# Kernel tuning notes

Hardware: AMD Instinct MI355X
Metric: run time of the kernel (lower is better)

The kernel has to match this reference:

```python
"""Hybrid bidirectional encoder trunk (DEPTH post-norm DeepNorm layers) applied with the same
weights to two request groups.

Inputs : x_prompt (BATCH, SEQ, D_MODEL), x_sample (DEC_BATCH, DEC_SEQ, D_MODEL), per-layer weights
         stacked along a leading DEPTH axis.
Outputs: (y_prompt (BATCH, SEQ, D_MODEL), y_sample (DEC_BATCH, DEC_SEQ, D_MODEL)).

Each layer:
  h   = x @ W_in                       single combined projection, columns split among head groups
  A   = 2-D neighbourhood attention    (4 heads, window min(8,ROWS) x 16, clamped, learned 2-D rel. bias)
  B   = grouped-query attention        (8 q heads / 2 kv heads, RMS-normed q,k, 2-D axial rotary)
  C   = chunked spatial gating (gMLP)  (4 channel groups, u * (W_s LN(v) + b) over 128-token chunks)
  x   = LN1(alpha * x + concat(A,B,C) @ W_out)
  x   = LN2(alpha * x + ExpertChoiceSwiGLU(x))
"""
import jax, jax.numpy as jnp
from jax import lax
import numpy as np

D_MODEL = 1024
BATCH = 4
SEQ = 4096
DEPTH = 4
DEC_BATCH = 16
DEC_SEQ = 4096

GRID_W = 64
HEAD_DIM = D_MODEL // 16
NA_HEADS = 4
NA_KH_MAX = 8
NA_KW = 16
GQA_HEADS = 8
GQA_KV_HEADS = 2
Q_BLOCK = 128
ROPE_THETA = 10000.0
SG_GROUPS = 4
SG_CHUNK = 128
NA_WIDTH = NA_HEADS * HEAD_DIM
GQA_WIDTH = GQA_HEADS * HEAD_DIM
KV_WIDTH = GQA_KV_HEADS * HEAD_DIM
SG_WIDTH = SG_GROUPS * HEAD_DIM
D_MIX = NA_WIDTH + GQA_WIDTH + SG_WIDTH
D_IN = 3 * NA_WIDTH + GQA_WIDTH + 2 * KV_WIDTH + 2 * SG_WIDTH
N_EXPERTS = 16
CAPACITY_FACTOR = 2
D_EXPERT = 2048
LN_EPS = 1e-5
QK_EPS = 1e-6
DN_ALPHA = (2 * DEPTH) ** 0.25
DN_BETA = (8 * DEPTH) ** -0.25


def layer_norm(x, g, b):
    xf = x.astype(jnp.float32)
    mu = jnp.mean(xf, -1, keepdims=True)
    var = jnp.mean(jnp.square(xf - mu), -1, keepdims=True)
    return ((xf - mu) * lax.rsqrt(var + LN_EPS) * g + b).astype(x.dtype)


def rms_norm(x, g):
    xf = x.astype(jnp.float32)
    return (xf * lax.rsqrt(jnp.mean(xf * xf, -1, keepdims=True) + QK_EPS) * g).astype(x.dtype)


def axial_rope_angles(S):
    t = jnp.arange(S)
    row = (t // GRID_W).astype(jnp.float32)
    col = (t % GRID_W).astype(jnp.float32)
    n_freq = HEAD_DIM // 4
    inv = ROPE_THETA ** (-jnp.arange(n_freq, dtype=jnp.float32) / n_freq)
    ang = jnp.concatenate([row[:, None] * inv, col[:, None] * inv], -1)
    return jnp.cos(ang), jnp.sin(ang)


def apply_rope(x, cos, sin):
    xf = x.astype(jnp.float32).reshape(*x.shape[:-1], HEAD_DIM // 2, 2)
    x0, x1 = xf[..., 0], xf[..., 1]
    c = cos[None, :, None, :]
    s = sin[None, :, None, :]
    out = jnp.stack([x0 * c - x1 * s, x0 * s + x1 * c], -1)
    return out.reshape(x.shape).astype(x.dtype)


def neighbourhood_attention(q, k, v, rpb):
    B, S, H, dh = q.shape
    rows = S // GRID_W
    kh = min(NA_KH_MAX, rows)
    qg = q.reshape(B, rows, GRID_W, H, dh)
    kg = k.reshape(B, rows, GRID_W, H, dh)
    vg = v.reshape(B, rows, GRID_W, H, dh)
    col = jnp.arange(GRID_W)
    col_start = jnp.clip(col - NA_KW // 2, 0, GRID_W - NA_KW)
    col_idx = col_start[:, None] + jnp.arange(NA_KW)[None, :]
    dcol = col_idx - col[:, None] + (NA_KW - 1)
    scale = HEAD_DIM ** -0.5

    def row_block(r):
        rs = jnp.clip(r - kh // 2, 0, rows - kh)
        qr = lax.dynamic_index_in_dim(qg, r, axis=1, keepdims=False)
        kb = lax.dynamic_slice_in_dim(kg, rs, kh, axis=1)
        vb = lax.dynamic_slice_in_dim(vg, rs, kh, axis=1)
        kn = kb[:, :, col_idx]
        vn = vb[:, :, col_idx]
        drow = rs + jnp.arange(kh) - r + (NA_KH_MAX - 1)
        bias = rpb[:, drow][:, :, dcol].transpose(0, 2, 1, 3)
        s = jnp.einsum('bwhd,biwjhd->bhwij', qr, kn,
                       preferred_element_type=jnp.float32) * scale + bias[None].astype(jnp.float32)
        p = jax.nn.softmax(s.reshape(B, H, GRID_W, kh * NA_KW), axis=-1)
        p = p.reshape(B, H, GRID_W, kh, NA_KW).astype(vn.dtype)
        return jnp.einsum('bhwij,biwjhd->bwhd', p, vn)

    o = lax.map(row_block, jnp.arange(rows))
    return jnp.moveaxis(o, 0, 1).reshape(B, S, H, dh)


def gqa_attention(q, k, v):
    B, S, H, dh = q.shape
    G = H // GQA_KV_HEADS
    nb = S // Q_BLOCK
    scale = HEAD_DIM ** -0.5
    qb = q.reshape(B, nb, Q_BLOCK, GQA_KV_HEADS, G, dh).transpose(1, 0, 2, 3, 4, 5)

    def block(qi):
        s = jnp.einsum('bqkgd,bskd->bkgqs', qi, k, preferred_element_type=jnp.float32) * scale
        p = jax.nn.softmax(s, axis=-1).astype(v.dtype)
        return jnp.einsum('bkgqs,bskd->bqkgd', p, v)

    o = lax.map(block, qb)
    return o.transpose(1, 0, 2, 3, 4, 5).reshape(B, S, H, dh)


def spatial_gating(u, v, w_s, b_s, g_v, b_v):
    B, S, G, c = v.shape
    vn = layer_norm(v, g_v, b_v)
    nc = S // SG_CHUNK
    vc = vn.reshape(B, nc, SG_CHUNK, G, c)
    mixed = jnp.einsum('gpq,bnqgc->bnpgc', w_s, vc) + b_s.T[None, None, :, :, None]
    return u * mixed.reshape(B, S, G, c)


def token_mixer(x, w_in, rpb, q_norm, k_norm, w_s, b_s, g_v, b_v, w_out, cos, sin):
    B, S, _ = x.shape
    h = x @ w_in
    sizes = (NA_WIDTH, NA_WIDTH, NA_WIDTH, GQA_WIDTH, KV_WIDTH, KV_WIDTH, SG_WIDTH, SG_WIDTH)
    points = [int(p) for p in np.cumsum(sizes)[:-1]]
    qa, ka, va, qb, kb, vb, uc, vc = jnp.split(h, points, axis=-1)

    def heads(t, n):
        return t.reshape(B, S, n, HEAD_DIM)

    ya = neighbourhood_attention(heads(qa, NA_HEADS), heads(ka, NA_HEADS), heads(va, NA_HEADS), rpb)
    qb = apply_rope(rms_norm(heads(qb, GQA_HEADS), q_norm), cos, sin)
    kb = apply_rope(rms_norm(heads(kb, GQA_KV_HEADS), k_norm), cos, sin)
    yb = gqa_attention(qb, kb, heads(vb, GQA_KV_HEADS))
    yc = spatial_gating(jax.nn.gelu(heads(uc, SG_GROUPS)), jax.nn.gelu(heads(vc, SG_GROUPS)),
                        w_s, b_s, g_v, b_v)
    y = jnp.concatenate([ya.reshape(B, S, NA_WIDTH), yb.reshape(B, S, GQA_WIDTH),
                         yc.reshape(B, S, SG_WIDTH)], axis=-1)
    return y @ w_out


def expert_choice_ffn(x, w_router, w_gate, w_up, w_down):
    B, S, D = x.shape
    n = B * S
    cap = CAPACITY_FACTOR * n // N_EXPERTS
    xt = x.reshape(n, D)
    aff = jax.nn.softmax((xt @ w_router).astype(jnp.float32), axis=-1)
    gate, idx = lax.top_k(aff.T, cap)
    xe = xt[idx]
    hid = jax.nn.silu(jnp.einsum('ecd,edf->ecf', xe, w_gate)) * jnp.einsum('ecd,edf->ecf', xe, w_up)
    ye = jnp.einsum('ecf,efd->ecd', hid, w_down) * gate[..., None].astype(x.dtype)
    out = jnp.zeros_like(xt).at[idx.reshape(-1)].add(ye.reshape(-1, D))
    return out.reshape(B, S, D)


def run_trunk(x, ln_in_g, ln_in_b, w_in, na_rpb, q_norm, k_norm, sg_w, sg_b, sg_ln_g, sg_ln_b,
              w_out, ln1_g, ln1_b, w_router, w_gate, w_up, w_down, ln2_g, ln2_b):
    S = x.shape[1]
    cos, sin = axial_rope_angles(S)
    x = layer_norm(x, ln_in_g, ln_in_b)
    for l in range(DEPTH):
        mix = token_mixer(x, w_in[l], na_rpb[l], q_norm[l], k_norm[l], sg_w[l], sg_b[l],
                          sg_ln_g[l], sg_ln_b[l], w_out[l], cos, sin)
        x = layer_norm(DN_ALPHA * x + mix, ln1_g[l], ln1_b[l])
        ffn = expert_choice_ffn(x, w_router[l], w_gate[l], w_up[l], w_down[l])
        x = layer_norm(DN_ALPHA * x + ffn, ln2_g[l], ln2_b[l])
    return x


def setup_inputs(seed: int = 0) -> dict:
    key = jax.random.key(seed)
    ks = jax.random.split(key, 21)
    f32 = jnp.float32

    def nrm(k, shape, scale):
        return jax.random.normal(k, shape, f32) * scale

    def gain(k, shape):
        return 1.0 + 0.02 * jax.random.normal(k, shape, f32)

    return {
        "x_prompt": nrm(ks[0], (BATCH, SEQ, D_MODEL), 1.0),
        "x_sample": nrm(ks[1], (DEC_BATCH, DEC_SEQ, D_MODEL), 1.0),
        "ln_in_g": gain(ks[2], (D_MODEL,)),
        "ln_in_b": nrm(ks[3], (D_MODEL,), 0.02),
        "w_in": nrm(ks[4], (DEPTH, D_MODEL, D_IN), D_MODEL ** -0.5),
        "na_rpb": nrm(ks[5], (DEPTH, NA_HEADS, 2 * NA_KH_MAX - 1, 2 * NA_KW - 1), 0.1),
        "q_norm": gain(ks[6], (DEPTH, HEAD_DIM)),
        "k_norm": gain(ks[7], (DEPTH, HEAD_DIM)),
        "sg_w": nrm(ks[8], (DEPTH, SG_GROUPS, SG_CHUNK, SG_CHUNK), SG_CHUNK ** -0.5),
        "sg_b": gain(ks[9], (DEPTH, SG_GROUPS, SG_CHUNK)),
        "sg_ln_g": gain(ks[10], (DEPTH, SG_GROUPS, HEAD_DIM)),
        "sg_ln_b": nrm(ks[11], (DEPTH, SG_GROUPS, HEAD_DIM), 0.02),
        "w_out": nrm(ks[12], (DEPTH, D_MIX, D_MODEL), DN_BETA * D_MIX ** -0.5),
        "ln1_g": gain(ks[13], (DEPTH, D_MODEL)),
        "ln1_b": nrm(ks[14], (DEPTH, D_MODEL), 0.02),
        "w_router": nrm(ks[15], (DEPTH, D_MODEL, N_EXPERTS), D_MODEL ** -0.5),
        "w_gate": nrm(ks[16], (DEPTH, N_EXPERTS, D_MODEL, D_EXPERT), D_MODEL ** -0.5),
        "w_up": nrm(ks[17], (DEPTH, N_EXPERTS, D_MODEL, D_EXPERT), D_MODEL ** -0.5),
        "w_down": nrm(ks[18], (DEPTH, N_EXPERTS, D_EXPERT, D_MODEL), DN_BETA * D_EXPERT ** -0.5),
        "ln2_g": gain(ks[19], (DEPTH, D_MODEL)),
        "ln2_b": nrm(ks[20], (DEPTH, D_MODEL), 0.02),
    }


def reference(x_prompt, x_sample, ln_in_g, ln_in_b, w_in, na_rpb, q_norm, k_norm, sg_w, sg_b,
              sg_ln_g, sg_ln_b, w_out, ln1_g, ln1_b, w_router, w_gate, w_up, w_down, ln2_g, ln2_b):
    y_prompt = run_trunk(x_prompt, ln_in_g, ln_in_b, w_in, na_rpb, q_norm, k_norm, sg_w, sg_b,
                         sg_ln_g, sg_ln_b, w_out, ln1_g, ln1_b, w_router, w_gate, w_up, w_down,
                         ln2_g, ln2_b)
    y_sample = run_trunk(x_sample, ln_in_g, ln_in_b, w_in, na_rpb, q_norm, k_norm, sg_w, sg_b,
                         sg_ln_g, sg_ln_b, w_out, ln1_g, ln1_b, w_router, w_gate, w_up, w_down,
                         ln2_g, ln2_b)
    return (y_prompt, y_sample)
```

## Files before the change

### kernel.hip

```cpp
#include <hip/hip_runtime.h>
#include <hip/hip_bf16.h>
#include <cstdio>
#include <cstdint>
#ifndef BAL_PROBE
#define BAL_PROBE 0
#endif
#ifndef BAL_PROBE_N
#define BAL_PROBE_N 0
#endif
#ifndef LN1_ROWS
#define LN1_ROWS 4
#endif
#ifndef GQA_MSUM
#define GQA_MSUM false
#endif
namespace pg8 {
#define PG8_LAS __attribute__((address_space(3)))
typedef unsigned short bf16_t;
typedef short bf16x8 __attribute__((ext_vector_type(8)));
typedef float f32x4 __attribute__((ext_vector_type(4)));
typedef unsigned u32x4 __attribute__((ext_vector_type(4)));
typedef int v4i_t __attribute__((ext_vector_type(4)));
typedef int v8i_t __attribute__((ext_vector_type(8)));
constexpr int BM = 256, BK = 64, HALF = 128, HTB = HALF * BK * 2  , STAGE_BYTES = 8 * HTB, NXCD = 8, WGM = 8;
// ... 910 lines not shown
#pragma unroll
    for (int r = 0; r < NR; ++r)
#pragma unroll
        for (int j = 0; j < 4; ++j) nx[r][j] = (u32x2){0u, 0u};
    if (m < TT) {
#pragma unroll
        for (int r = 0; r < NR; ++r)
#pragma unroll
            for (int j = 0; j < 4; ++j) nx[r][j] = *(const u32x2*)(X + (size_t)(m + r) * DM + 4 * lane + 256 * j); }
    for (; m < TT; m += NR * F.NGW) {
        f32x4 v[NR][4];
#pragma unroll
        for (int r = 0; r < NR; ++r)
#pragma unroll
            for (int j = 0; j < 4; ++j) v[r][j] = bf4(nx[r][j]);
        { const int mn = m + NR * F.NGW;
          if (mn < TT) {
#pragma unroll
            for (int r = 0; r < NR; ++r)
#pragma unroll
                for (int j = 0; j < 4; ++j) nx[r][j] = *(const u32x2*)(X + (size_t)(mn + r) * DM + 4 * lane + 256 * j); } }
        float mu[NR], rs[NR];
#pragma unroll
        for (int r = 0; r < NR; ++r) row_ln_stats(v[r], g, b, lane, mu[r], rs[r]);
        if (lane == 0) {
#pragma unroll
            for (int r = 0; r < NR; r += 2) { f32x4 st; st[0] = mu[r]; st[1] = rs[r]; st[2] = mu[r + 1]; st[3] = rs[r + 1]; *(f32x4*)(ST + (size_t)(m + r) * 2) = st; } }
#pragma unroll
        for (int r = 0; r < NR; ++r)
#pragma unroll
            for (int j = 0; j < 4; ++j) *(unsigned*)(XB8 + (size_t)(m + r) * DM + 4 * lane + 256 * j) = pk4_fp8(v[r][j][0], v[r][j][1], v[r][j][2], v[r][j][3]);
        float lg[NR][16];
#pragma unroll
        for (int e = 0; e < 16; ++e) { f32x4 a[NR];
#pragma unroll
            for (int r = 0; r < NR; ++r) a[r] = (f32x4){0.f, 0.f, 0.f, 0.f};
#pragma unroll
            for (int j = 0; j < 4; ++j) { const f32x4 w = *(const LAS f32x4*)(wl + e * DM + 4 * lane + 256 * j);
#pragma unroll
                for (int r = 0; r < NR; ++r) a[r] += v[r][j] * w; }
#pragma unroll
            for (int r = 0; r < NR; ++r) lg[r][e] = (a[r][0] + a[r][1]) + (a[r][2] + a[r][3]);
            if ((e & 3) == 3) asm volatile("" ::: "memory"); }
        float af[NR];
#pragma unroll
        for (int r = 0; r < NR; ++r) af[r] = router_reduce(lg[r], lane);
        if ((lane & 3) == 0) { const size_t off = (m < T_P) ? (size_t)e_mine * T_P + m : (size_t)16 * T_P + (size_t)e_mine * T_S + (m - T_P);
#pragma unroll
            for (int r = 0; r < NR; ++r) AFF[off + r] = af[r]; }
    }
    __syncthreads();
}

constexpr int TK_COPIES = 8, TK_STRIDE = 2048;
template <int NB>
__device__ __forceinline__ void bin_search(LAS unsigned* hist, LAS unsigned* wtot, LAS unsigned* res, unsigned remaining, int tid, int lane, int wave, unsigned& bin, unsigned& rem_out) {
    constexpr int BPT = NB / 512;
    unsigned hb[BPT]; unsigned own = 0;
#pragma unroll
    for (int k = 0; k < BPT; ++k) { unsigned a = 0;
#pragma unroll
        for (int c = 0; c < TK_COPIES; ++c) a += hist[c * TK_STRIDE + tid * BPT + k];
        hb[k] = a; own += a; }
    unsigned x = own;
#pragma unroll
    for (int o = 1; o < 64; o <<= 1) { const unsigned y = (unsigned)__builtin_amdgcn_ds_bpermute((lane + o) << 2, (int)x); if (lane + o < 64) x += y; }
    if (lane == 0) wtot[wave] = x;
    __syncthreads();
    unsigned above = 0;
#pragma unroll
    for (int w = 0; w < 8; ++w) above += (w > wave) ? wtot[w] : 0u;
    const unsigned suf_incl = x + above, suf_excl = suf_incl - own;
    if (suf_excl < remaining && remaining <= suf_incl) {
        unsigned c = suf_excl; bool done = false;
#pragma unroll
        for (int k = BPT - 1; k >= 0; --k) { if (!done && c + hb[k] >= remaining) { res[0] = (unsigned)(tid * BPT + k); res[1] = remaining - c; done = true; } c += hb[k]; }
    }
    __syncthreads();
    bin = res[0]; rem_out = res[1];
    __syncthreads();
}
template <int NPT>
__device__ __forceinline__ void topk_block(Frame& F, const unsigned* vals, int cap, int slotbase, int tokbase, int e, unsigned char* ws) {
    LAS unsigned* hist = (LAS unsigned*)F.lds; LAS unsigned* wtot = hist + TK_COPIES * TK_STRIDE; LAS unsigned* res = wtot + 16;
    const int base = F.wave * (NPT * 64) + F.lane;
    unsigned v[NPT];
#pragma unroll
    for (int j = 0; j < NPT; ++j) v[j] = vals[base + j * 64];
    LAS unsigned* hc = hist + (F.lane & 7) * TK_STRIDE;
    unsigned remaining = (unsigned)cap, prefix = 0, bin;
#define TK_ZERO() do { for (int i = F.tid; i < TK_COPIES * TK_STRIDE; i += 512) hist[i] = 0u; __syncthreads(); } while (0)
#define TK_ADD(idx) (void)__hip_atomic_fetch_add(&hc[(idx)], 1u, __ATOMIC_RELAXED, __HIP_MEMORY_SCOPE_WORKGROUP)
    TK_ZERO();
#pragma unroll
    for (int j = 0; j < NPT; ++j) { unsigned vv = v[j]; asm volatile("" : "+v"(vv) :: "memory"); TK_ADD(vv >> 21); }
    __syncthreads();
    bin_search<2048>(hist, wtot, res, remaining, F.tid, F.lane, F.wave, bin, remaining); prefix = bin;
    TK_ZERO();
#pragma unroll
    for (int j = 0; j < NPT; ++j) { unsigned vv = v[j]; asm volatile("" : "+v"(vv) :: "memory"); if ((vv >> 21) == prefix) TK_ADD((vv >> 10) & 2047u); }
    __syncthreads();
    bin_search<2048>(hist, wtot, res, remaining, F.tid, F.lane, F.wave, bin, remaining); prefix = (prefix << 11) | bin;
    TK_ZERO();
#pragma unroll
    for (int j = 0; j < NPT; ++j) { unsigned vv = v[j]; asm volatile("" : "+v"(vv) :: "memory"); if ((vv >> 10) == prefix) TK_ADD(vv & 1023u); }
    __syncthreads();
    bin_search<1024>(hist, wtot, res, remaining, F.tid, F.lane, F.wave, bin, remaining);
#undef TK_ZERO
#undef TK_ADD
    const unsigned thr = (prefix << 10) | bin, need_eq = remaining;
    unsigned cg = 0, ce = 0;
#pragma unroll
    for (int j = 0; j < NPT; ++j) { unsigned vv = v[j]; asm volatile("" : "+v"(vv)); cg += (unsigned)__popcll(__ballot(vv > thr)); ce += (unsigned)__popcll(__ballot(vv == thr)); asm volatile("" : "+v"(cg), "+v"(ce)); }
    if (F.lane == 0) { wtot[F.wave] = cg; wtot[8 + F.wave] = ce; }
    __syncthreads();
    unsigned run_gt = 0, run_eq = 0;
#pragma unroll
    for (int w = 0; w < 8; ++w) { run_gt += (w < F.wave) ? wtot[w] : 0u; run_eq += (w < F.wave) ? wtot[8 + w] : 0u; }
    int* IDX = (int*)(ws + WS_IDX); float* GATE = (float*)(ws + WS_GATE); int* SLOTOF = (int*)(ws + WS_SLOTOF);
    const unsigned long long ltmask = (1ull << F.lane) - 1ull;
#pragma unroll
    for (int j = 0; j < NPT; ++j) {
        unsigned vv = v[j]; asm volatile("" : "+v"(vv));
        const bool gt = vv > thr, eq = vv == thr;
        const unsigned long long bg = __ballot(gt), be = __ballot(eq);
        const unsigned gb = (unsigned)__popcll(bg & ltmask), eb = (unsigned)__popcll(be & ltmask);
        const unsigned eq_rank = run_eq + eb;
        const bool sel = gt || (eq && eq_rank < need_eq);
        const unsigned slot = run_gt + gb + (eq_rank < need_eq ? eq_rank : need_eq);
        const int tok = tokbase + base + j * 64;
        if (sel) { IDX[slotbase + slot] = tok; GATE[slotbase + slot] = __builtin_bit_cast(float, vv); }
        SLOTOF[(size_t)e * TT + tok] = sel ? (int)(slotbase + slot) : -1;
        run_gt += (unsigned)__popcll(bg); run_eq += (unsigned)__popcll(be); asm volatile("" : "+v"(run_gt), "+v"(run_eq));
    }
    __syncthreads();
}
__device__ __forceinline__ void topk_phase(Frame& F, unsigned char* ws) {
    if (blockIdx.x >= 32) return;
    const int g = blockIdx.x >> 4, e = blockIdx.x & 15;
    const unsigned* aff = (const unsigned*)(ws + WS_AFF);
    if (g == 0) topk_block<T_P / 512>(F, aff + (size_t)e * T_P, CAP_P, e * CAP_P, 0, e, ws);
    else        topk_block<T_S / 512>(F, aff + (size_t)16 * T_P + (size_t)e * T_S, CAP_S, ROWS_P + e * CAP_S, T_P, e, ws);
}

__device__ __forceinline__ void gather_phase(Frame& F, unsigned char* ws) {
    const int* IDX = (const int*)(ws + WS_IDX); const unsigned char* XB8 = ws + WS_XB8; unsigned char* XE = ws + WS_H;
    for (int r = F.gw; r < ROWS_E; r += F.NGW) { const int tok = IDX[r];
        *(u32x4*)(XE + (size_t)r * DM + 16 * F.lane) = *(const u32x4*)(XB8 + (size_t)tok * DM + 16 * F.lane); }
}

template <bool DRY> __device__ __forceinline__ void combine_phase(Frame& F, float* X, const bf16* SB, const float* g1, const float* b1, const float* g, const float* b, unsigned char* ws, bool last_layer) {
    const int* SLOTOF = (const int*)(ws + WS_SLOTOF); const unsigned char* YE = ws + WS_H; bf16* XB = (bf16*)(ws + (DRY ? WS_DUMMY + 16 * MiB : WS_XB)); float* Xo = DRY ? (float*)(ws + WS_DUMMY + 16 * MiB) : X;
    const int lane = F.lane;
    int m = 2 * F.gw;
    int so_n = (m < TT) ? SLOTOF[(size_t)(lane & 15) * TT + m + ((lane >> 4) & 1)] : -1;
    for (; m < TT; m += 2 * F.NGW) {
        const int so = so_n; const int mn = m + 2 * F.NGW;
        so_n = (mn < TT) ? SLOTOF[(size_t)(lane & 15) * TT + mn + ((lane >> 4) & 1)] : -1;
        f32x4 v0[4], v1[4];
#pragma unroll
        for (int j = 0; j < 4; ++j) { v0[j] = bf4(*(const u32x2*)(SB + (size_t)m * DM + 4 * lane + 256 * j)); v1[j] = bf4(*(const u32x2*)(SB + (size_t)(m + 1) * DM + 4 * lane + 256 * j)); }
        { const f32x4 st = *(const f32x4*)((const float*)(ws + WS_STATS) + (size_t)m * 2);
#pragma unroll
          for (int j = 0; j < 4; ++j) { const f32x4 gg = *(const f32x4*)(g1 + 4 * lane + 256 * j) * DN_ALPHA, bb = *(const f32x4*)(b1 + 4 * lane + 256 * j) * DN_ALPHA;
              v0[j] = (v0[j] - st[0]) * st[1] * gg + bb; v1[j] = (v1[j] - st[2]) * st[3] * gg + bb; } }
        constexpr int CK = 4;
        unsigned m0 = (unsigned)__ballot(so >= 0); unsigned m1 = (m0 >> 16) & 0xffffu; m0 &= 0xffffu;
        unsigned w0[CK][4], w1[CK][4]; float f0[CK], f1[CK];
#pragma unroll
        for (int k = 0; k < CK; ++k) {
            const int e0 = m0 ? __builtin_ctz(m0) : 0, e1 = m1 ? __builtin_ctz(m1) : 0;
            const int sl0 = __builtin_amdgcn_readlane(so, e0), sl1 = __builtin_amdgcn_readlane(so, 16 + e1);
            const size_t r0 = (size_t)(m0 ? sl0 : 0) * DM, r1 = (size_t)(m1 ? sl1 : 0) * DM;
            f0[k] = m0 ? (1.0f / YE_SCALE) : 0.f; f1[k] = m1 ? (1.0f / YE_SCALE) : 0.f;
#pragma unroll
            for (int j = 0; j < 4; ++j) { w0[k][j] = *(const unsigned*)(YE + r0 + 4 * lane + 256 * j); w1[k][j] = *(const unsigned*)(YE + r1 + 4 * lane + 256 * j); }
            m0 &= m0 - 1; m1 &= m1 - 1;
        }
#pragma unroll
        for (int k = 0; k < CK; ++k)
#pragma unroll
            for (int j = 0; j < 4; ++j) {
                { const f32x2v lo = __builtin_amdgcn_cvt_pk_f32_fp8((int)w0[k][j], false), hi = __builtin_amdgcn_cvt_pk_f32_fp8((int)w0[k][j], true);
                  v0[j][0] += lo[0] * f0[k]; v0[j][1] += lo[1] * f0[k]; v0[j][2] += hi[0] * f0[k]; v0[j][3] += hi[1] * f0[k]; }
                { const f32x2v lo = __builtin_amdgcn_cvt_pk_f32_fp8((int)w1[k][j], false), hi = __builtin_amdgcn_cvt_pk_f32_fp8((int)w1[k][j], true);
                  v1[j][0] += lo[0] * f1[k]; v1[j][1] += lo[1] * f1[k]; v1[j][2] += hi[0] * f1[k]; v1[j][3] += hi[1] * f1[k]; }
            }
        while (m0) { const int sl = __builtin_amdgcn_readlane(so, __builtin_ctz(m0)); m0 &= m0 - 1;
#pragma unroll
            for (int j = 0; j < 4; ++j) { const unsigned w = *(const unsigned*)(YE + (size_t)sl * DM + 4 * lane + 256 * j);
                const f32x2v lo = __builtin_amdgcn_cvt_pk_f32_fp8((int)w, false), hi = __builtin_amdgcn_cvt_pk_f32_fp8((int)w, true);
                v0[j][0] += lo[0] * (1.0f / YE_SCALE); v0[j][1] += lo[1] * (1.0f / YE_SCALE); v0[j][2] += hi[0] * (1.0f / YE_SCALE); v0[j][3] += hi[1] * (1.0f / YE_SCALE); } }
        while (m1) { const int sl = __builtin_amdgcn_readlane(so, 16 + __builtin_ctz(m1)); m1 &= m1 - 1;
#pragma unroll
            for (int j = 0; j < 4; ++j) { const unsigned w = *(const unsigned*)(YE + (size_t)sl * DM + 4 * lane + 256 * j);
                const f32x2v lo = __builtin_amdgcn_cvt_pk_f32_fp8((int)w, false), hi = __builtin_amdgcn_cvt_pk_f32_fp8((int)w, true);
                v1[j][0] += lo[0] * (1.0f / YE_SCALE); v1[j][1] += lo[1] * (1.0f / YE_SCALE); v1[j][2] += hi[0] * (1.0f / YE_SCALE); v1[j][3] += hi[1] * (1.0f / YE_SCALE); } }
        row_ln(v0, g, b, lane); row_ln(v1, g, b, lane);
        if (last_layer) {
#pragma unroll
            for (int j = 0; j < 4; ++j) { *(f32x4*)(Xo + (size_t)m * DM + 4 * lane + 256 * j) = v0[j]; *(f32x4*)(Xo + (size_t)(m + 1) * DM + 4 * lane + 256 * j) = v1[j]; }
        } else { store_row_bf(v0, XB + (size_t)m * DM, lane); store_row_bf(v1, XB + (size_t)(m + 1) * DM, lane); }
    }
}

template <bool NA>
__device__ __forceinline__ void attn_wave(const bf16* __restrict__ Qb, const bf16* __restrict__ Kb, const bf16* __restrict__ Vb, bf16* __restrict__ Ob, int ntiles,
                                          LAS unsigned char* wl, const LAS float* rpbh, int rr, int rs, int qh, int lane) {
    const int r = lane & 31, h = lane >> 5;
    bf16x8 qf[4];
#pragma unroll
    for (int d0 = 0; d0 < 4; ++d0) qf[d0] = *(const bf16x8*)(Qb + (size_t)r * DIN + 16 * d0 + 8 * h);
    f32x16 o0, o1;
#pragma unroll
    for (int i = 0; i < 16; ++i) { o0[i] = 0.f; o1[i] = 0.f; }
    float m = -1e30f, l = 0.f;
    LAS unsigned char* vl = wl; LAS float* wsf = (LAS float*)(wl + 4608);
    const bf16* vsrc = Vb + (size_t)(lane >> 3) * DIN + 8 * (lane & 7);
    const bf16* ksrc = Kb + (size_t)r * DIN + 8 * h;
    const int vwoff = (lane >> 3) * 144 + (lane & 7) * 16;
    const int i16 = lane & 15, tq = i16 >> 2, tp = i16 & 3, blk = (lane >> 4) & 1;
    const int troff = (4 * h + tq) * 144 + (16 * blk + 4 * tp) * 2;
    const int qc = 32 * qh + r; const int cs = qc - 8 < 0 ? 0 : (qc - 8 > 48 ? 48 : qc - 8);
    for (int t = 0; t < ntiles; ++t) {
        const size_t ko = (size_t)(32 * t) * DIN;
        bf16x8 kf[4];
#pragma unroll
        for (int d0 = 0; d0 < 4; ++d0) kf[d0] = *(const bf16x8*)(ksrc + ko + 16 * d0);
        u32x4 vr[4];
#pragma unroll
        for (int i = 0; i < 4; ++i) vr[i] = *(const u32x4*)(vsrc + ko + (size_t)(8 * i) * DIN);
        f32x16 s;
#pragma unroll
        for (int i = 0; i < 16; ++i) s[i] = 0.f;
#pragma unroll
        for (int d0 = 0; d0 < 4; ++d0) s = MFMA32(kf[d0], qf[d0], s);
        unsigned okm = 0xffffu;
        if (NA) {
            okm = 0u; const int kr = rs + (t >> 1), kh = t & 1, brow = (kr - rr + 7) * 31;
#pragma unroll
            for (int i = 0; i < 16; ++i) { const int kc = 32 * kh + crow(i, h); const bool ok = (kc >= cs) && (kc < cs + 16); const int idx = ok ? brow + kc - qc + 15 : 0;
                const float bia = rpbh[idx]; s[i] = ok ? s[i] + bia : -1e30f; okm |= ok ? (1u << i) : 0u; }
        }
        float mx = s[0];
#pragma unroll
        for (int i = 1; i < 16; ++i) mx = fmaxf(mx, s[i]);
        mx = max32(mx);
        const float mn = fmaxf(m, mx), alpha = __builtin_amdgcn_exp2f(m - mn); m = mn;
        float rsum = 0.f;
#pragma unroll
        for (int i = 0; i < 16; ++i) { float p = __builtin_amdgcn_exp2f(s[i] - mn); if (NA) p = ((okm >> i) & 1u) ? p : 0.f; s[i] = p; rsum += p; }
        l = l * alpha + rsum;
#pragma unroll
        for (int i = 0; i < 4; ++i) *(LAS u32x4*)(vl + vwoff + i * 8 * 144) = vr[i];
        if (h == 0) wsf[r] = alpha;
        asm volatile("s_waitcnt lgkmcnt(0)" ::: "memory");
#pragma unroll
        for (int g4 = 0; g4 < 4; ++g4) { const f32x4 a4 = *(const LAS f32x4*)(wsf + 8 * g4 + 4 * h);
#pragma unroll
            for (int j = 0; j < 4; ++j) { o0[4 * g4 + j] *= a4[j]; o1[4 * g4 + j] *= a4[j]; } }
        u32x4 pw0, pw1;
        pw0.x = pg8::cvt_pk_bf16(s[0], s[1]); pw0.y = pg8::cvt_pk_bf16(s[2], s[3]); pw0.z = pg8::cvt_pk_bf16(s[4], s[5]); pw0.w = pg8::cvt_pk_bf16(s[6], s[7]);
        pw1.x = pg8::cvt_pk_bf16(s[8], s[9]); pw1.y = pg8::cvt_pk_bf16(s[10], s[11]); pw1.z = pg8::cvt_pk_bf16(s[12], s[13]); pw1.w = pg8::cvt_pk_bf16(s[14], s[15]);
        const bf16x8 pa0 = __builtin_bit_cast(bf16x8, pw0), pa1 = __builtin_bit_cast(bf16x8, pw1);
#pragma unroll
        for (int sp = 0; sp < 2; ++sp) {
#pragma unroll
            for (int db = 0; db < 2; ++db) {
                const s16x4 lo = tr_read(vl + troff + (16 * sp) * 144 + 64 * db), hi = tr_read(vl + troff + (16 * sp + 8) * 144 + 64 * db);
                const bf16x8 bfr = __builtin_shufflevector(lo, hi, 0, 1, 2, 3, 4, 5, 6, 7);
                if (db == 0) o0 = MFMA32(sp ? pa1 : pa0, bfr, o0); else o1 = MFMA32(sp ? pa1 : pa0, bfr, o1);
            }
        }
        asm volatile("s_waitcnt lgkmcnt(0)" ::: "memory");
    }
    l = sum32(l);
    if (h == 0) wsf[32 + r] = l;
    asm volatile("s_waitcnt lgkmcnt(0)" ::: "memory");
#pragma unroll
    for (int i = 0; i < 16; ++i) { const int q = crow(i, h); const float rl = 1.0f / wsf[32 + q];
        Ob[(size_t)q * DM + r] = (bf16)f2bf(o0[i] * rl); Ob[(size_t)q * DM + 32 + r] = (bf16)f2bf(o1[i] * rl); }
    asm volatile("s_waitcnt lgkmcnt(0)" ::: "memory");
}

__device__ __forceinline__ void sgu_part(Frame& F, int l, const float* sg_b, unsigned char* ws) {
    const bf16* H = (const bf16*)(ws + WS_H); bf16* Y = (bf16*)(ws + WS_HID); const bf16* WSB = (const bf16*)(ws + wset(l) + WS_WSBF);
    const int lane = F.lane, r = lane & 31, h = lane >> 5;
    LAS unsigned char* vnl = F.lds;
    const int pt = F.wave >> 1, ct = F.wave & 1;
    const int i16 = lane & 15, tq = i16 >> 2, tp = i16 & 3, blk = (lane >> 4) & 1;
    u32x4 stg[2];
    { const int u = F.vcu; if (u < NBATCH * 32 * 4) { const int g = u & 3, ch = (u >> 2) & 31, b = u >> 7; const size_t tok0 = (size_t)b * SEQ + ch * 128;
#pragma unroll
        for (int i = 0; i < 2; ++i) { const int idx = F.tid + 512 * i, row = idx >> 3, chunk = idx & 7; stg[i] = *(const u32x4*)(H + (tok0 + row) * DIN + H_VC + 64 * g + 8 * chunk); } } }
    for (int u = F.vcu; u < NBATCH * 32 * 4; u += F.G) {
        const int g = u & 3, ch = (u >> 2) & 31, b = u >> 7; const size_t tok0 = (size_t)b * SEQ + ch * 128;
#pragma unroll
        for (int i = 0; i < 2; ++i) { const int idx = F.tid + 512 * i, row = idx >> 3, chunk = idx & 7; *(LAS u32x4*)(vnl + row * 144 + chunk * 16) = stg[i]; }
        __syncthreads();
        { const int un = u + F.G; if (un < NBATCH * 32 * 4) { const int gn = un & 3, chn = (un >> 2) & 31, bn = un >> 7; const size_t tokn = (size_t)bn * SEQ + chn * 128;
#pragma unroll
            for (int i = 0; i < 2; ++i) { const int idx = F.tid + 512 * i, row = idx >> 3, chunk = idx & 7; stg[i] = *(const u32x4*)(H + (tokn + row) * DIN + H_VC + 64 * gn + 8 * chunk); } } }
        unsigned short uu[16];
#pragma unroll
        for (int i = 0; i < 16; ++i) uu[i] = H[(tok0 + 32 * pt + crow(i, h)) * DIN + H_UC + 64 * g + 32 * ct + r];
        f32x16 z;
#pragma unroll
        for (int i = 0; i < 16; ++i) z[i] = 0.f;
#pragma unroll
        for (int s = 0; s < 8; ++s) {
            const bf16x8 a = *(const bf16x8*)(WSB + ((size_t)(g * 128 + 32 * pt + r) * 128 + 16 * s + 8 * h));
            const s16x4 lo = tr_read(vnl + (16 * s + 8 * h + tq) * 144 + (32 * ct + 16 * blk + 4 * tp) * 2), hi = tr_read(vnl + (16 * s + 8 * h + 4 + tq) * 144 + (32 * ct + 16 * blk + 4 * tp) * 2);
            z = MFMA32(a, __builtin_shufflevector(lo, hi, 0, 1, 2, 3, 4, 5, 6, 7), z);
        }
        const float* bs = sg_b + ((size_t)l * 4 + g) * 128;
#pragma unroll
        for (int i = 0; i < 16; ++i) { const int pp = 32 * pt + crow(i, h); const size_t tok = tok0 + pp; const int c = 32 * ct + r;
            Y[tok * DM + Y_SG + 64 * g + c] = (bf16)f2bf(bf2f(uu[i]) * (z[i] + bs[pp])); }
        __syncthreads();
    }
}
__device__ __forceinline__ void gqa_part(int vcu, int G, int tid, char* lds, unsigned char* ws, const float* qn, const float* kn) {
    const bf16* H = (const bf16*)(ws + WS_H); bf16* Y = (bf16*)(ws + WS_HID);
    float gq = 0.f, gk = 0.f;
    for (int i = 0; i < 64; ++i) { gq = fmaxf(gq, fabsf(qn[i])); gk = fmaxf(gk, fabsf(kn[i])); }
    const bool nomax = (64.0f * C2 * gq * gk) * 1.02f <= 40.0f;
    if (nomax) {
        for (int id = vcu; id < NBATCH * 8 * 16; id += G) {
            const int qb = id & 15, hg = (id >> 4) & 3, kvh = (id >> 6) & 1, b = id >> 7, hq = kvh * 4 + hg;
            const size_t t0 = (size_t)b * SEQ;
            attn_body::attn_unit<8, true, GQA_MSUM>((const attn_body::bf16*)(H + (t0 + 256 * qb) * DIN + H_GQ + 64 * hq), (const attn_body::bf16*)(H + t0 * DIN + H_GK + 64 * kvh),
                                          (const attn_body::bf16*)(H + t0 * DIN + H_GV + 64 * kvh), (attn_body::bf16*)(Y + (t0 + 256 * qb) * DM + Y_GQA + 64 * hq), lds, tid);
        }
    } else {
        for (int id = vcu; id < NBATCH * 8 * 16; id += G) {
            const int qb = id & 15, hg = (id >> 4) & 3, kvh = (id >> 6) & 1, b = id >> 7, hq = kvh * 4 + hg;
            const size_t t0 = (size_t)b * SEQ;
            attn_body::attn_unit<8, false>((const attn_body::bf16*)(H + (t0 + 256 * qb) * DIN + H_GQ + 64 * hq), (const attn_body::bf16*)(H + t0 * DIN + H_GK + 64 * kvh),
                                           (const attn_body::bf16*)(H + t0 * DIN + H_GV + 64 * kvh), (attn_body::bf16*)(Y + (t0 + 256 * qb) * DM + Y_GQA + 64 * hq), lds, tid);
        }
    }
    __syncthreads();
}
typedef float f32x4_t __attribute__((ext_vector_type(4)));
#define MFMA16(a, b, c) __builtin_amdgcn_mfma_f32_16x16x32_bf16((a), (b), (c), 0, 0, 0)
constexpr int NA_VP = 144;
__device__ __forceinline__ void na_wave(const bf16* __restrict__ H, const LAS unsigned char* vl, bf16* __restrict__ Y, const LAS float* rpbh, int b, int hd, int rr, int rs, int qb4, int lane) {
    const int n16 = lane & 15, g = lane >> 4;
    const int c0 = 16 * qb4, w0 = (16 * qb4 - 8 < 0) ? 0 : (16 * qb4 - 8 > 32 ? 32 : 16 * qb4 - 8);
    const size_t t0 = (size_t)b * SEQ, qtok = t0 + rr * 64 + c0 + n16;
    bf16x8 qf[2];
#pragma unroll
    for (int ks = 0; ks < 2; ++ks) qf[ks] = *(const bf16x8*)(H + qtok * DIN + H_NAQ + 64 * hd + 32 * ks + 8 * g);
    f32x4_t s[16];
    const bf16* kb = H + (t0 + rs * 64 + w0 + 8 * (n16 >> 2) + (n16 & 3)) * DIN + H_NAK + 64 * hd + 8 * g;
    {
        bf16x8 kf[16][2];
#pragma unroll
        for (int T = 0; T < 16; ++T) { const bf16* kp = kb + (size_t)((T >> 1) * 64 + 4 * (T & 1)) * DIN; kf[T][0] = *(const bf16x8*)kp; kf[T][1] = *(const bf16x8*)(kp + 32); }
        asm volatile("" ::: "memory");
#pragma unroll
        for (int T = 0; T < 16; ++T) { f32x4_t z = {0.f, 0.f, 0.f, 0.f}; z = MFMA16(kf[T][0], qf[0], z); s[T] = MFMA16(kf[T][1], qf[1], z); }
    }
    const int qc = c0 + n16, cs = qc - 8 < 0 ? 0 : (qc - 8 > 48 ? 48 : qc - 8);
    const LAS float* tb[8];
#pragma unroll
    for (int j = 0; j < 8; ++j) { const int kc = w0 + 8 * g + 4 * (j >> 2) + (j & 3); const bool ok = (unsigned)(kc - cs) < 16u; tb[j] = rpbh + (rs - rr + 7) * 32 + (ok ? kc - qc + 15 : 31); }
    float mx = -1e30f;
#pragma unroll
    for (int T = 0; T < 16; ++T)
#pragma unroll
        for (int i = 0; i < 4; ++i) { const float v = s[T][i] + tb[(T & 1) * 4 + i][(T >> 1) * 32]; s[T][i] = v; mx = fmaxf(mx, v); }
    mx = max16(mx); mx = max32(mx);
    float sum = 0.f;
#pragma unroll
    for (int T = 0; T < 16; ++T)
#pragma unroll
        for (int i = 0; i < 4; ++i) { const float p = __builtin_amdgcn_exp2f(s[T][i] - mx); s[T][i] = p; sum += p; }
    sum = sum16(sum); sum = sum32(sum);
    f32x4_t o[4];
#pragma unroll
    for (int db = 0; db < 4; ++db) o[db] = (f32x4_t){0.f, 0.f, 0.f, 0.f};
    const LAS unsigned char* vb = vl + (w0 + 8 * g + (n16 >> 2)) * NA_VP + (n16 & 3) * 8;
#pragma unroll
    for (int kr = 0; kr < 8; ++kr) {
        u32x4 pw; pw.x = pg8::cvt_pk_bf16(s[2 * kr][0], s[2 * kr][1]); pw.y = pg8::cvt_pk_bf16(s[2 * kr][2], s[2 * kr][3]);
        pw.z = pg8::cvt_pk_bf16(s[2 * kr + 1][0], s[2 * kr + 1][1]); pw.w = pg8::cvt_pk_bf16(s[2 * kr + 1][2], s[2 * kr + 1][3]);
        const bf16x8 pb = __builtin_bit_cast(bf16x8, pw);
#pragma unroll
        for (int db = 0; db < 4; ++db) { const LAS unsigned char* vp = vb + (kr * 64) * NA_VP + db * 32;
            const s16x4 lo = tr_read(vp), hi = tr_read(vp + 4 * NA_VP);
            o[db] = MFMA16(__builtin_shufflevector(lo, hi, 0, 1, 2, 3, 4, 5, 6, 7), pb, o[db]); }
    }
    const float rl = 1.0f / sum;
    bf16* yp = Y + qtok * DM + Y_NA + 64 * hd + 4 * g;
#pragma unroll
    for (int db = 0; db < 4; ++db) { u32x2 w; w.x = pg8::cvt_pk_bf16(o[db][0] * rl, o[db][1] * rl); w.y = pg8::cvt_pk_bf16(o[db][2] * rl, o[db][3] * rl); *(u32x2*)(yp + 16 * db) = w; }
}
__device__ __forceinline__ void na_part(Frame& F, int l, const float* na_rpb, unsigned char* ws) {
    const bf16* H = (const bf16*)(ws + WS_H); bf16* Y = (bf16*)(ws + WS_HID);
    LAS float* rpbl = (LAS float*)(F.lds + 90112);
    for (int i = F.tid; i < 4 * 15 * 32; i += 512) { const int c = i & 31, hr = i >> 5; rpbl[i] = (c < 31) ? na_rpb[(size_t)l * 4 * 15 * 31 + hr * 31 + c] * LOG2E : -1e30f; }
    LAS unsigned char* vl = F.lds;
    u32x4 stg[9];
#define NA_VSRC(id_) (H + ((size_t)((id_) >> 7) * SEQ + (2 * ((id_) & 31) - 4 < 0 ? 0 : (2 * ((id_) & 31) - 4 > 56 ? 56 : 2 * ((id_) & 31) - 4)) * 64) * DIN + H_NAV + 64 * (((id_) >> 5) & 3))
    if (F.vcu < NBATCH * 4 * 32) { const bf16* vsrc = NA_VSRC(F.vcu);
#pragma unroll
        for (int i = 0; i < 9; ++i) { const int idx = F.tid + 512 * i, tok = idx >> 3, ch = idx & 7; stg[i] = *(const u32x4*)(vsrc + (size_t)tok * DIN + ch * 8); } }
    for (int id = F.vcu; id < NBATCH * 4 * 32; id += F.G) {
        const int rp = id & 31, hd = (id >> 5) & 3, b = id >> 7, rr0 = 2 * rp;
        const int sb = rr0 - 4 < 0 ? 0 : (rr0 - 4 > 56 ? 56 : rr0 - 4);
        __syncthreads();
#pragma unroll
        for (int i = 0; i < 9; ++i) { const int idx = F.tid + 512 * i, tok = idx >> 3, ch = idx & 7; *(LAS u32x4*)(vl + tok * NA_VP + ch * 16) = stg[i]; }
        __syncthreads();
        { const int idn = id + F.G; if (idn < NBATCH * 4 * 32) { const bf16* vsrc = NA_VSRC(idn);
#pragma unroll
            for (int i = 0; i < 9; ++i) { const int idx = F.tid + 512 * i, tok = idx >> 3, ch = idx & 7; stg[i] = *(const u32x4*)(vsrc + (size_t)tok * DIN + ch * 8); } } }
        const int rr = rr0 + (F.wave >> 2); const int rs = rr - 4 < 0 ? 0 : (rr - 4 > 56 ? 56 : rr - 4);
        na_wave(H, vl + (rs - sb) * 64 * NA_VP, Y, rpbl + hd * 480, b, hd, rr, rs, F.wave & 3, F.lane);
    }
#undef NA_VSRC
    __syncthreads();
}

__device__ __forceinline__ void frame_init(Frame& F, LAS unsigned char* lds, int wave_s) {
    int t = wave_s * 64 + (int)__builtin_amdgcn_mbcnt_hi(~0u, __builtin_amdgcn_mbcnt_lo(~0u, 0u)); asm volatile("" : "+v"(t));
    F.lds = lds; F.tid = t; F.lane = t & 63; F.wave = __builtin_amdgcn_readfirstlane(t >> 6);
    int G_ = gridDim.x; asm volatile("" : "+s"(G_));
    F.G = G_; { const int bx = blockIdx.x; F.vcu = (F.G % 8 == 0) ? (bx % 8) * (F.G / 8) + bx / 8 : bx; }
    F.gw = F.vcu * NWAVES + F.wave; F.NGW = F.G * NWAVES;
}
#ifndef MK_FUSED
#define MK_FUSED 1
#endif
struct Args { const float* in[21]; float* out; unsigned char* ws; int l_lo, l_hi, ph_lo, ph_hi, use_bar, pad; };
constexpr int NPH = 10;

__global__ void __launch_bounds__(NWAVES * 64, 2) enc_fwd(Args a) {
    extern __shared__ __attribute__((aligned(16))) unsigned char lds[];
    int wave_s_ = __builtin_amdgcn_readfirstlane((int)threadIdx.x >> 6); asm volatile("" : "+s"(wave_s_));
    Frame F0; frame_init(F0, (LAS unsigned char*)lds, wave_s_);
#define FRAME() Frame F; frame_init(F, (LAS unsigned char*)lds, wave_s_)
    volatile LAS unsigned* MISC = (volatile LAS unsigned*)(F0.lds + MISC_OFF);
    for (int u = F0.tid; u < (LDS_BYTES - LDSCTL_OFF) / 4; u += NWAVES * 64) ((LAS unsigned*)(F0.lds + LDSCTL_OFF))[u] = 0u;
    __syncthreads();
    unsigned* ctl = (unsigned*)(a.ws + WS_CTL);
    XcdBarrier bar; bar.bar = ctl + CW_BAR; bar.x = 0; bar.st = nullptr;
    if (a.use_bar) bar = xcd_barrier_post(ctl + CW_BAR, MISC + 8);
#if MK_FUSED
#define SEAM() xcd_barrier(bar)
#else
#define SEAM() do { if (a.use_bar) xcd_barrier(bar); } while (0)
#endif
    typedef const __attribute__((address_space(4))) Args* KArgP;
#define KA() ({ KArgP p_ = (KArgP)__builtin_amdgcn_kernarg_segment_ptr(); asm volatile("" : "+s"(p_)); p_; })
#if !MK_FUSED
    const int lo = a.ph_lo, hi = a.ph_hi;
#endif
#ifndef ONLY_PH
#define ONLY_PH -1
#endif
#if MK_FUSED
#define IN(k) (ONLY_PH < 0 || ONLY_PH == (k))
#else
#define IN(k) ((ONLY_PH < 0 || ONLY_PH == (k)) && lo <= (k) && (k) < hi)
#endif
#ifndef REP0
#define REP0 1
#endif
#ifndef REP2
#define REP2 1
#endif
#ifndef REP4
#define REP4 1
#endif
#ifndef REP9
#define REP9 1
#endif
#ifndef REP1
#define REP1 1
#endif
#ifndef REP2A
#define REP2A 1
#endif
#ifndef REP2B
#define REP2B 1
#endif
#ifndef REP2C
#define REP2C 1
#endif
#ifndef NA_VAR
#define NA_VAR 1
#endif
#ifndef REP3
#define REP3 1
#endif
#ifndef REPP
#define REPP 1
#endif
#ifndef REP5
#define REP5 1
#endif
#ifndef REP6
#define REP6 1
#endif
#ifndef REP7
#define REP7 1
#endif
#ifndef REP8
#define REP8 1
#endif
#define REPEAT(n) _Pragma("nounroll") for (int rep_ = 0; rep_ < (n); ++rep_)
#if MK_FUSED
    for (int l = 0; l < NLAYER; ++l) {
#else
    for (int l = a.l_lo; l < a.l_hi; ++l) {
#endif
        if (IN(0) && (l == 0 || REP0 > 1)) {
            REPEAT(l == 0 ? REP0 : REP0 - 1) { FRAME(); KArgP k = KA(); conv_phase(F, l, k->in[4], k->in[12], k->in[16], k->in[17], k->in[18], k->in[8], k->ws, 0, 1 << 30, F.gw, F.NGW, true); }
            if (l == 0) REPEAT(REPP) { FRAME(); KArgP k = KA(); prologue_phase(F, k->in[0], k->in[1], k->in[2], k->in[3], k->out, k->ws); }
            SEAM();
        }
        if (IN(1)) REPEAT(REP1) {
            FRAME(); KArgP k = KA(); unsigned char* ws = k->ws;
            pg8::Gemm g{(const bf16*)(ws + WS_XB), (const bf16*)(ws + wset(l) + WS_WIN), TT, DIN, DM, 0};
            pg8::RotOrder S; S.init(TT, DIN, F.G, (int)blockIdx.x);
            EpiIn E{(bf16*)(ws + WS_H), k->in[6] + l * 64, k->in[7] + l * 64, k->in[10] + l * 256, k->in[11] + l * 256, (const float*)(ws + WS_ROPE), (bf16*)(ws + WS_VT)};
            pg8::gemm_phase<EpiIn, pg8::RotOrder, true, true, false, false, false, true>(F.lds, g, S, E, F.tid);
            SEAM();
        }
        if (IN(2)) REPEAT(REP2) {
            REPEAT(REP2A) { FRAME(); KArgP k = KA(); sgu_part(F, l, k->in[9], k->ws); }
            REPEAT(REP2B) { FRAME(); KArgP k = KA(); gqa_part(F.vcu, F.G, F.tid, (char*)lds, k->ws, k->in[6] + l * 64, k->in[7] + l * 64); }
            REPEAT(REP2C) { FRAME(); KArgP k = KA(); na_part(F, l, k->in[5], k->ws); }
            SEAM();
        }
        if (IN(3)) {
            REPEAT(REP3 - 1) {
                FRAME(); KArgP k = KA(); unsigned char* ws = k->ws;
                pg8::Gemm g{(const bf16*)(ws + WS_HID), (const bf16*)(ws + wset(l) + WS_WOUT), TT, DM, DM, 0};
                pg8::StaticOrder S; S.init(TT, DM, F.G, (int)blockIdx.x);
                EpiRes E{(const bf16*)(ws + WS_XB), (bf16*)(ws + WS_DUMMY)};
                pg8::gemm_phase<EpiRes, pg8::StaticOrder, true, true, false, false, false, true>(F.lds, g, S, E, F.tid);
                SEAM();
            }
            FRAME(); KArgP k = KA(); unsigned char* ws = k->ws;
            pg8::Gemm g{(const bf16*)(ws + WS_HID), (const bf16*)(ws + wset(l) + WS_WOUT), TT, DM, DM, 0};
            pg8::StaticOrder S; S.init(TT, DM, F.G, (int)blockIdx.x);
            EpiRes E{(const bf16*)(ws + WS_XB), (bf16*)(ws + WS_SB)};
            pg8::gemm_phase<EpiRes, pg8::StaticOrder, true, true, false, false, false, true>(F.lds, g, S, E, F.tid);
            SEAM();
        }
        if (IN(4)) { REPEAT(REP4 - 1) { FRAME(); KArgP k = KA(); ln1_router_mfma<true>(F, (const bf16*)(k->ws + WS_SB), k->in[13] + l * DM, k->in[14] + l * DM, k->in[15] + (size_t)l * DM * NEXP, k->ws); SEAM(); }
            FRAME(); KArgP k = KA(); ln1_router_mfma<false>(F, (const bf16*)(k->ws + WS_SB), k->in[13] + l * DM, k->in[14] + l * DM, k->in[15] + (size_t)l * DM * NEXP, k->ws); SEAM(); }
        if (IN(5)) REPEAT(REP5) { FRAME(); KArgP k = KA(); topk_phase(F, k->ws);
            if (l + 1 < NLAYER && blockIdx.x >= 32) { FRAME(); KArgP k2 = KA(); conv_phase(F, l + 1, k2->in[4], k2->in[12], k2->in[16], k2->in[17], k2->in[18], k2->in[8], k2->ws, 0, CONV_SPLIT_ITEMS, (blockIdx.x - 32) * NWAVES + F.wave, (gridDim.x - 32) * NWAVES, false); }
            SEAM(); }
        if (IN(7)) REPEAT(REP7) {
            FRAME(); KArgP k = KA(); unsigned char* ws = k->ws;
            pg8::Gemm g{(const bf16*)(ws + WS_XB8), (const bf16*)(ws + wset(l) + WS_WGU), ROWS_E, 4096, DM / 2, (size_t)4096 * DM, (const int*)(ws + WS_IDX)};
            pg8::StaticOrder S; S.init(ROWS_E, 4096, F.G, (int)blockIdx.x);
            EpiSwiglu E{ws + WS_HID};
            pg8::gemm_phase<EpiSwiglu, pg8::StaticOrder, true, true, true, true, true, true>(F.lds, g, S, E, F.tid);
            SEAM();
        }
        if (IN(8)) REPEAT(REP8) {
            FRAME(); KArgP k = KA(); unsigned char* ws = k->ws;
            pg8::Gemm g{(const bf16*)(ws + WS_HID), (const bf16*)(ws + wset(l) + WS_WD), ROWS_E, DM, DEXP / 2, (size_t)DM * DEXP};
            pg8::StaticOrder S; S.init(ROWS_E, DM, F.G, (int)blockIdx.x);
            EpiDown E{ws + WS_H, (const float*)(ws + WS_GATE)};
            pg8::gemm_phase<EpiDown, pg8::StaticOrder, true, true, true, true, false, true>(F.lds, g, S, E, F.tid);
            SEAM();
        }
#if BAL_PROBE_N
        if (IN(8)) REPEAT(BAL_PROBE_N) {
            FRAME(); KArgP k = KA(); unsigned char* ws = k->ws;
            pg8::Gemm g{(const bf16*)(ws + WS_HID), (const bf16*)(ws + wset(l) + WS_WD), ROWS_E, DM, DEXP / 2, (size_t)DM * DEXP};
            pg8::StaticOrder S; S.init(ROWS_E, DM, F.G, (int)blockIdx.x);
            EpiDown E{ws + WS_DUMMY, (const float*)(ws + WS_GATE)};
// ... 39 lines not shown
```

Measured before the change: 10.76 ms.

## Combine four rows per wave in MoE combine, prioritize upper GQA waves

The MoE combine/LN2 phase now handles four token rows per wave instead of two. It uses the full 64-bit ballot to gather expert slots for all four rows and batches their fp8 expert-output loads, which gives more memory-level parallelism per iteration. Separately, waves 4 and up raise their scheduling priority during the GQA attention loop. Lane-id computation is also moved into inline asm, likely so the compiler cannot rematerialize it. More rows per wave raises register pressure and halves the number of iterations, which may hurt load balance across waves.

```diff
diff --git a/kernel.hip b/kernel.hip
--- a/kernel.hip
+++ b/kernel.hip
@@ -1086,55 +1086,65 @@
 template <bool DRY> __device__ __forceinline__ void combine_phase(Frame& F, float* X, const bf16* SB, const float* g1, const float* b1, const float* g, const float* b, unsigned char* ws, bool last_layer) {
     const int* SLOTOF = (const int*)(ws + WS_SLOTOF); const unsigned char* YE = ws + WS_H; bf16* XB = (bf16*)(ws + (DRY ? WS_DUMMY + 16 * MiB : WS_XB)); float* Xo = DRY ? (float*)(ws + WS_DUMMY + 16 * MiB) : X;
     const int lane = F.lane;
-    int m = 2 * F.gw;
-    int so_n = (m < TT) ? SLOTOF[(size_t)(lane & 15) * TT + m + ((lane >> 4) & 1)] : -1;
-    for (; m < TT; m += 2 * F.NGW) {
-        const int so = so_n; const int mn = m + 2 * F.NGW;
-        so_n = (mn < TT) ? SLOTOF[(size_t)(lane & 15) * TT + mn + ((lane >> 4) & 1)] : -1;
-        f32x4 v0[4], v1[4];
-#pragma unroll
-        for (int j = 0; j < 4; ++j) { v0[j] = bf4(*(const u32x2*)(SB + (size_t)m * DM + 4 * lane + 256 * j)); v1[j] = bf4(*(const u32x2*)(SB + (size_t)(m + 1) * DM + 4 * lane + 256 * j)); }
-        { const f32x4 st = *(const f32x4*)((const float*)(ws + WS_STATS) + (size_t)m * 2);
+    constexpr int NRC = 4;
+    int m = NRC * F.gw;
+    int so_n = (m < TT) ? SLOTOF[(size_t)(lane & 15) * TT + m + (lane >> 4)] : -1;
+    for (; m < TT; m += NRC * F.NGW) {
+        const int so = so_n; const int mn = m + NRC * F.NGW;
+        so_n = (mn < TT) ? SLOTOF[(size_t)(lane & 15) * TT + mn + (lane >> 4)] : -1;
+        f32x4 v[NRC][4];
+#pragma unroll
+        for (int r = 0; r < NRC; ++r)
+#pragma unroll
+            for (int j = 0; j < 4; ++j) v[r][j] = bf4(*(const u32x2*)(SB + (size_t)(m + r) * DM + 4 * lane + 256 * j));
+        { const f32x4 sa = *(const f32x4*)((const float*)(ws + WS_STATS) + (size_t)m * 2), sb2 = *(const f32x4*)((const float*)(ws + WS_STATS) + (size_t)m * 2 + 4);
 #pragma unroll
           for (int j = 0; j < 4; ++j) { const f32x4 gg = *(const f32x4*)(g1 + 4 * lane + 256 * j) * DN_ALPHA, bb = *(const f32x4*)(b1 + 4 * lane + 256 * j) * DN_ALPHA;
-              v0[j] = (v0[j] - st[0]) * st[1] * gg + bb; v1[j] = (v1[j] - st[2]) * st[3] * gg + bb; } }
+              v[0][j] = (v[0][j] - sa[0]) * sa[1] * gg + bb; v[1][j] = (v[1][j] - sa[2]) * sa[3] * gg + bb; v[2][j] = (v[2][j] - sb2[0]) * sb2[1] * gg + bb; v[3][j] = (v[3][j] - sb2[2]) * sb2[3] * gg + bb; } }
         constexpr int CK = 4;
-        unsigned m0 = (unsigned)__ballot(so >= 0); unsigned m1 = (m0 >> 16) & 0xffffu; m0 &= 0xffffu;
-        unsigned w0[CK][4], w1[CK][4]; float f0[CK], f1[CK];
-#pragma unroll
-        for (int k = 0; k < CK; ++k) {
-            const int e0 = m0 ? __builtin_ctz(m0) : 0, e1 = m1 ? __builtin_ctz(m1) : 0;
-            const int sl0 = __builtin_amdgcn_readlane(so, e0), sl1 = __builtin_amdgcn_readlane(so, 16 + e1);
-            const size_t r0 = (size_t)(m0 ? sl0 : 0) * DM, r1 = (size_t)(m1 ? sl1 : 0) * DM;
-            f0[k] = m0 ? (1.0f / YE_SCALE) : 0.f; f1[k] = m1 ? (1.0f / YE_SCALE) : 0.f;
-#pragma unroll
-            for (int j = 0; j < 4; ++j) { w0[k][j] = *(const unsigned*)(YE + r0 + 4 * lane + 256 * j); w1[k][j] = *(const unsigned*)(YE + r1 + 4 * lane + 256 * j); }
-            m0 &= m0 - 1; m1 &= m1 - 1;
-        }
+        const unsigned long long bal = __ballot(so >= 0);
+        unsigned mk[NRC];
+#pragma unroll
+        for (int r = 0; r < NRC; ++r) mk[r] = (unsigned)(bal >> (16 * r)) & 0xffffu;
+        unsigned w[NRC][CK][4]; float f[NRC][CK];
 #pragma unroll
         for (int k = 0; k < CK; ++k)
 #pragma unroll
-            for (int j = 0; j < 4; ++j) {
-                { const f32x2v lo = __builtin_amdgcn_cvt_pk_f32_fp8((int)w0[k][j], false), hi = __builtin_amdgcn_cvt_pk_f32_fp8((int)w0[k][j], true);
-                  v0[j][0] += lo[0] * f0[k]; v0[j][1] += lo[1] * f0[k]; v0[j][2] += hi[0] * f0[k]; v0[j][3] += hi[1] * f0[k]; }
-                { const f32x2v lo = __builtin_amdgcn_cvt_pk_f32_fp8((int)w1[k][j], false), hi = __builtin_amdgcn_cvt_pk_f32_fp8((int)w1[k][j], true);
-                  v1[j][0] += lo[0] * f1[k]; v1[j][1] += lo[1] * f1[k]; v1[j][2] += hi[0] * f1[k]; v1[j][3] += hi[1] * f1[k]; }
+            for (int r = 0; r < NRC; ++r) {
+                const int e = mk[r] ? __builtin_ctz(mk[r]) : 0;
+                const int sl = __builtin_amdgcn_readlane(so, 16 * r + e);
+                const size_t ro = (size_t)(mk[r] ? sl : 0) * DM;
+                f[r][k] = mk[r] ? (1.0f / YE_SCALE) : 0.f;
+#pragma unroll
+                for (int j = 0; j < 4; ++j) w[r][k][j] = *(const unsigned*)(YE + ro + 4 * lane + 256 * j);
+                mk[r] &= mk[r] - 1;
             }
-        while (m0) { const int sl = __builtin_amdgcn_readlane(so, __builtin_ctz(m0)); m0 &= m0 - 1;
-#pragma unroll
-            for (int j = 0; j < 4; ++j) { const unsigned w = *(const unsigned*)(YE + (size_t)sl * DM + 4 * lane + 256 * j);
-                const f32x2v lo = __builtin_amdgcn_cvt_pk_f32_fp8((int)w, false), hi = __builtin_amdgcn_cvt_pk_f32_fp8((int)w, true);
-                v0[j][0] += lo[0] * (1.0f / YE_SCALE); v0[j][1] += lo[1] * (1.0f / YE_SCALE); v0[j][2] += hi[0] * (1.0f / YE_SCALE); v0[j][3] += hi[1] * (1.0f / YE_SCALE); } }
-        while (m1) { const int sl = __builtin_amdgcn_readlane(so, 16 + __builtin_ctz(m1)); m1 &= m1 - 1;
-#pragma unroll
-            for (int j = 0; j < 4; ++j) { const unsigned w = *(const unsigned*)(YE + (size_t)sl * DM + 4 * lane + 256 * j);
-                const f32x2v lo = __builtin_amdgcn_cvt_pk_f32_fp8((int)w, false), hi = __builtin_amdgcn_cvt_pk_f32_fp8((int)w, true);
-                v1[j][0] += lo[0] * (1.0f / YE_SCALE); v1[j][1] += lo[1] * (1.0f / YE_SCALE); v1[j][2] += hi[0] * (1.0f / YE_SCALE); v1[j][3] += hi[1] * (1.0f / YE_SCALE); } }
-        row_ln(v0, g, b, lane); row_ln(v1, g, b, lane);
+#pragma unroll
+        for (int k = 0; k < CK; ++k)
+#pragma unroll
+            for (int r = 0; r < NRC; ++r)
+#pragma unroll
+                for (int j = 0; j < 4; ++j) {
+                    const f32x2v lo = __builtin_amdgcn_cvt_pk_f32_fp8((int)w[r][k][j], false), hi = __builtin_amdgcn_cvt_pk_f32_fp8((int)w[r][k][j], true);
+                    v[r][j][0] += lo[0] * f[r][k]; v[r][j][1] += lo[1] * f[r][k]; v[r][j][2] += hi[0] * f[r][k]; v[r][j][3] += hi[1] * f[r][k]; }
+#pragma unroll
+        for (int r = 0; r < NRC; ++r) {
+            unsigned mr = mk[r];
+            while (mr) { const int sl = __builtin_amdgcn_readlane(so, 16 * r + __builtin_ctz(mr)); mr &= mr - 1;
+#pragma unroll
+                for (int j = 0; j < 4; ++j) { const unsigned ww = *(const unsigned*)(YE + (size_t)sl * DM + 4 * lane + 256 * j);
+                    const f32x2v lo = __builtin_amdgcn_cvt_pk_f32_fp8((int)ww, false), hi = __builtin_amdgcn_cvt_pk_f32_fp8((int)ww, true);
+                    v[r][j][0] += lo[0] * (1.0f / YE_SCALE); v[r][j][1] += lo[1] * (1.0f / YE_SCALE); v[r][j][2] += hi[0] * (1.0f / YE_SCALE); v[r][j][3] += hi[1] * (1.0f / YE_SCALE); } } }
+#pragma unroll
+        for (int r = 0; r < NRC; ++r) row_ln(v[r], g, b, lane);
         if (last_layer) {
 #pragma unroll
-            for (int j = 0; j < 4; ++j) { *(f32x4*)(Xo + (size_t)m * DM + 4 * lane + 256 * j) = v0[j]; *(f32x4*)(Xo + (size_t)(m + 1) * DM + 4 * lane + 256 * j) = v1[j]; }
-        } else { store_row_bf(v0, XB + (size_t)m * DM, lane); store_row_bf(v1, XB + (size_t)(m + 1) * DM, lane); }
+            for (int r = 0; r < NRC; ++r)
+#pragma unroll
+                for (int j = 0; j < 4; ++j) *(f32x4*)(Xo + (size_t)(m + r) * DM + 4 * lane + 256 * j) = v[r][j];
+        } else {
+#pragma unroll
+            for (int r = 0; r < NRC; ++r) store_row_bf(v[r], XB + (size_t)(m + r) * DM, lane); }
     }
 }
 
@@ -1259,6 +1269,7 @@
     float gq = 0.f, gk = 0.f;
     for (int i = 0; i < 64; ++i) { gq = fmaxf(gq, fabsf(qn[i])); gk = fmaxf(gk, fabsf(kn[i])); }
     const bool nomax = (64.0f * C2 * gq * gk) * 1.02f <= 40.0f;
+    if (__builtin_amdgcn_readfirstlane(tid >> 6) >= 4) __builtin_amdgcn_s_setprio(1);
     if (nomax) {
         for (int id = vcu; id < NBATCH * 8 * 16; id += G) {
             const int qb = id & 15, hg = (id >> 4) & 3, kvh = (id >> 6) & 1, b = id >> 7, hq = kvh * 4 + hg;
@@ -1274,6 +1285,7 @@
                                            (const attn_body::bf16*)(H + t0 * DIN + H_GV + 64 * kvh), (attn_body::bf16*)(Y + (t0 + 256 * qb) * DM + Y_GQA + 64 * hq), lds, tid);
         }
     }
+    __builtin_amdgcn_s_setprio(0);
     __syncthreads();
 }
 typedef float f32x4_t __attribute__((ext_vector_type(4)));
@@ -1359,7 +1371,8 @@
 }
 
 __device__ __forceinline__ void frame_init(Frame& F, LAS unsigned char* lds, int wave_s) {
-    int t = wave_s * 64 + (int)__builtin_amdgcn_mbcnt_hi(~0u, __builtin_amdgcn_mbcnt_lo(~0u, 0u)); asm volatile("" : "+v"(t));
+    int ln; asm volatile("v_mbcnt_lo_u32_b32 %0, -1, 0\n\tv_mbcnt_hi_u32_b32 %0, -1, %0" : "=v"(ln));
+    int t = wave_s * 64 + ln; asm volatile("" : "+v"(t));
     F.lds = lds; F.tid = t; F.lane = t & 63; F.wave = __builtin_amdgcn_readfirstlane(t >> 6);
     int G_ = gridDim.x; asm volatile("" : "+s"(G_));
     F.G = G_; { const int bx = blockIdx.x; F.vcu = (F.G % 8 == 0) ? (bx % 8) * (F.G / 8) + bx / 8 : bx; }
```

Result: no change. 10.69 ms (-0.7%).
